# Kernel optimization log

Measured on AMD Instinct MI355X. Metric: run time of the kernel, lower is better.

## Reference

```python
"""Hybrid decoder trunk: 4 layers, each with parallel token mixers merged by per-channel sigmoid gates, plus a squared-ReLU MLP.

Mixer A is a multi-scale causal pooling mixer (PoolFormer style). Mixer B is native sparse attention (NSA style) with compressed, selected-block and sliding-window branches.

Input x: (BATCH, SEQ, D_MODEL) float32. Output: (BATCH, SEQ, D_MODEL).
"""
import jax, jax.numpy as jnp
from jax import lax
import numpy as np

D_MODEL = 1024
BATCH = 8
SEQ = 4096
DEPTH = 4

POOL_WINDOWS = (2, 4, 8, 16)
POOL_GROUPS = len(POOL_WINDOWS)
POOL_WIDTH = D_MODEL // 2
POOL_GW = POOL_WIDTH // POOL_GROUPS
N_HEADS = 16
HEAD_DIM = 64
N_KV_GROUPS = 2
HPG = N_HEADS // N_KV_GROUPS
NSA_WIDTH = N_HEADS * HEAD_DIM
KV_WIDTH = N_KV_GROUPS * HEAD_DIM
CMP_LEN = 32
CMP_STRIDE = 16
CMP_HIDDEN = 256
SEL_BLOCK = 64
N_SEL = 16
WINDOW = 512
Q_BLOCK = 64
SEL_BONUS = 1e4
NEG_INF = -1e30
ROPE_THETA = 10000.0
D_FF = 4 * D_MODEL
RMS_EPS = 1e-6
IN_SIZES = (POOL_WIDTH, NSA_WIDTH, KV_WIDTH, KV_WIDTH, KV_WIDTH, KV_WIDTH, KV_WIDTH, KV_WIDTH, 3 * N_HEADS, 2 * D_MODEL)
N_IN = sum(IN_SIZES)
IN_SPLITS = tuple(int(v) for v in np.cumsum(IN_SIZES)[:-1])


def rms_norm(x, g):
    xf = x.astype(jnp.float32)
    y = xf * lax.rsqrt(jnp.mean(xf * xf, axis=-1, keepdims=True) + RMS_EPS)
    return (y * g.astype(jnp.float32)).astype(x.dtype)


def rope_tables(pos):
    inv = ROPE_THETA ** (-jnp.arange(0, HEAD_DIM, 2, dtype=jnp.float32) / HEAD_DIM)
    ang = pos.astype(jnp.float32)[:, None] * inv[None, :]
    ang = jnp.concatenate([ang, ang], axis=-1)
    return jnp.cos(ang), jnp.sin(ang)


def apply_rope(x, cos, sin):
    x1, x2 = jnp.split(x, 2, axis=-1)
    rot = jnp.concatenate([-x2, x1], axis=-1)
    y = x.astype(jnp.float32) * cos[:, None, :] + rot.astype(jnp.float32) * sin[:, None, :]
    return y.astype(x.dtype)


def masked_softmax(s, mask):
    s = jnp.where(mask, s.astype(jnp.float32), NEG_INF)
    return jnp.where(mask, jax.nn.softmax(s, axis=-1), 0.0)


def pool_mixer(u, w_pool, pool_scale):
    B, S, _ = u.shape
    uf = u.astype(jnp.float32)
    csum = jnp.pad(jnp.cumsum(uf, axis=1), ((0, 0), (1, 0), (0, 0)))
    t = jnp.arange(S)
    diffs = []
    for g, w in enumerate(POOL_WINDOWS):
        c = csum[:, :, g * POOL_GW:(g + 1) * POOL_GW]
        upper = c[:, 1:]
        lower = jnp.pad(c, ((0, 0), (w - 1, 0), (0, 0)))[:, :S]
        count = jnp.minimum(t + 1, w).astype(jnp.float32)[None, :, None]
        diffs.append((upper - lower) / count - uf[:, :, g * POOL_GW:(g + 1) * POOL_GW])
    d = jnp.stack(diffs, axis=2)
    y = jnp.einsum('bsgc,gcd->bsgd', d, w_pool.astype(jnp.float32)).reshape(B, S, POOL_WIDTH)
    return (y * pool_scale.astype(jnp.float32)).astype(u.dtype)


def compress(k, pe, w1, w2):
    B, S, G, dh = k.shape
    r = CMP_LEN // CMP_STRIDE
    n_chunks = S // CMP_STRIDE
    n_cmp = n_chunks - r + 1
    ch = k.reshape(B, n_chunks, CMP_STRIDE, G, dh)
    blocks = jnp.concatenate([ch[:, j:j + n_cmp] for j in range(r)], axis=2)
    blocks = blocks + pe[None, None, :, None, :]
    flat = blocks.transpose(0, 1, 3, 2, 4).reshape(B, n_cmp, G, CMP_LEN * dh)
    return jax.nn.gelu(flat @ w1) @ w2


def nsa_mixer(q, kc, vc, ks, vs, kw, vw, g_nsa, pe_k, pe_v, w_ck1, w_ck2, w_cv1, w_cv2):
    B, S = q.shape[:2]
    G, dh = N_KV_GROUPS, HEAD_DIM
    cos, sin = rope_tables(jnp.arange(S))
    q = apply_rope(q.reshape(B, S, N_HEADS, dh), cos, sin).reshape(B, S, G, HPG, dh)
    ks = apply_rope(ks.reshape(B, S, G, dh), cos, sin)
    kw = apply_rope(kw.reshape(B, S, G, dh), cos, sin)
    vs = vs.reshape(B, S, G, dh)
    vw = vw.reshape(B, S, G, dh)
    k_cmp = compress(kc.reshape(B, S, G, dh), pe_k, w_ck1, w_ck2)
    v_cmp = compress(vc.reshape(B, S, G, dh), pe_v, w_cv1, w_cv2)
    n_cmp = k_cmp.shape[1]
    cmp_start = jnp.arange(n_cmp) * CMP_STRIDE
    cmp_end = cmp_start + CMP_LEN - 1
    ccos, csin = rope_tables(cmp_end)
    k_cmp = apply_rope(k_cmp, ccos, csin)
    n_slc = S // SEL_BLOCK
    k_blk = ks.reshape(B, n_slc, SEL_BLOCK, G, dh).transpose(0, 3, 1, 2, 4)
    v_blk = vs.reshape(B, n_slc, SEL_BLOCK, G, dh).transpose(0, 3, 1, 2, 4)
    slc_start = jnp.arange(n_slc) * SEL_BLOCK
    slc_idx = jnp.arange(n_slc)
    overlap = ((cmp_start[:, None] <= slc_start[None, :] + SEL_BLOCK - 1)
               & (cmp_end[:, None] >= slc_start[None, :])).astype(jnp.float32)
    n_pick = min(N_SEL, n_slc)
    gather_blocks = jax.vmap(jax.vmap(lambda kb, i: kb[i]))
    win_len = Q_BLOCK + WINDOW - 1
    kw_pad = jnp.pad(kw, ((0, 0), (WINDOW - 1, 0), (0, 0), (0, 0)))
    vw_pad = jnp.pad(vw, ((0, 0), (WINDOW - 1, 0), (0, 0), (0, 0)))
    scale = HEAD_DIM ** -0.5
    gates = jax.nn.sigmoid(g_nsa.astype(jnp.float32)).reshape(B, S, G, HPG, 3)

    def block(s0):
        t = s0 + jnp.arange(Q_BLOCK)
        qb = lax.dynamic_slice_in_dim(q, s0, Q_BLOCK, axis=1)
        gb = lax.dynamic_slice_in_dim(gates, s0, Q_BLOCK, axis=1)
        s_c = jnp.einsum('bqghd,bngd->bghqn', qb, k_cmp) * scale
        p_c = masked_softmax(s_c, cmp_end[None, :] <= t[:, None])
        o_c = jnp.einsum('bghqn,bngd->bqghd', p_c, v_cmp)
        imp = jnp.einsum('bghqn,nj->bgqj', p_c, overlap)
        causal = slc_start[None, :] <= t[:, None]
        cur = t // SEL_BLOCK
        forced = causal & ((slc_idx[None, :] == 0) | (slc_idx[None, :] >= cur[:, None] - 1))
        score = jnp.where(forced, SEL_BONUS, jnp.where(causal, imp, NEG_INF))
        top_v, idx = lax.top_k(score, n_pick)
        sel_ok = top_v > 0.5 * NEG_INF
        idx_flat = idx.reshape(B, G, Q_BLOCK * n_pick)
        k_sel = gather_blocks(k_blk, idx_flat).reshape(B, G, Q_BLOCK, n_pick * SEL_BLOCK, dh)
        v_sel = gather_blocks(v_blk, idx_flat).reshape(B, G, Q_BLOCK, n_pick * SEL_BLOCK, dh)
        key_pos = idx[..., None] * SEL_BLOCK + jnp.arange(SEL_BLOCK)
        ok = (sel_ok[..., None] & (key_pos <= t[:, None, None])).reshape(B, G, Q_BLOCK, n_pick * SEL_BLOCK)
        s_s = jnp.einsum('bqghd,bgqkd->bghqk', qb, k_sel) * scale
        p_s = masked_softmax(s_s, ok[:, :, None])
        o_s = jnp.einsum('bghqk,bgqkd->bqghd', p_s, v_sel)
        kwb = lax.dynamic_slice_in_dim(kw_pad, s0, win_len, axis=1)
        vwb = lax.dynamic_slice_in_dim(vw_pad, s0, win_len, axis=1)
        kpos = s0 - (WINDOW - 1) + jnp.arange(win_len)
        wmask = (kpos[None, :] <= t[:, None]) & (kpos[None, :] > t[:, None] - WINDOW) & (kpos[None, :] >= 0)
        s_w = jnp.einsum('bqghd,bkgd->bghqk', qb, kwb) * scale
        p_w = masked_softmax(s_w, wmask)
        o_w = jnp.einsum('bghqk,bkgd->bqghd', p_w, vwb)
        o = gb[..., 0:1] * o_c + gb[..., 1:2] * o_s + gb[..., 2:3] * o_w
        return o.reshape(B, Q_BLOCK, NSA_WIDTH)

    out = lax.map(block, jnp.arange(S // Q_BLOCK) * Q_BLOCK)
    return out.transpose(1, 0, 2, 3).reshape(B, S, NSA_WIDTH)


def setup_inputs(seed: int = 0) -> dict:
    key = jax.random.key(seed)
    ks = jax.random.split(key, 20)
    f32 = jnp.float32

    def nrm(k, shape, fan_in):
        return jax.random.normal(k, shape, f32) * (fan_in ** -0.5)

    return {
        'x': jax.random.normal(ks[0], (BATCH, SEQ, D_MODEL), f32),
        'norm_mix': 1.0 + 0.05 * jax.random.normal(ks[1], (DEPTH, D_MODEL), f32),
        'w_in': nrm(ks[2], (DEPTH, D_MODEL, N_IN), D_MODEL),
        'w_pool': nrm(ks[3], (DEPTH, POOL_GROUPS, POOL_GW, POOL_GW), POOL_GW),
        'pool_scale': 1.0 + 0.1 * jax.random.normal(ks[4], (DEPTH, POOL_WIDTH), f32),
        'pe_k': 0.1 * jax.random.normal(ks[5], (DEPTH, CMP_LEN, HEAD_DIM), f32),
        'pe_v': 0.1 * jax.random.normal(ks[6], (DEPTH, CMP_LEN, HEAD_DIM), f32),
        'w_ck1': nrm(ks[7], (DEPTH, CMP_LEN * HEAD_DIM, CMP_HIDDEN), CMP_LEN * HEAD_DIM),
        'w_ck2': nrm(ks[8], (DEPTH, CMP_HIDDEN, HEAD_DIM), CMP_HIDDEN),
        'w_cv1': nrm(ks[9], (DEPTH, CMP_LEN * HEAD_DIM, CMP_HIDDEN), CMP_LEN * HEAD_DIM),
        'w_cv2': nrm(ks[10], (DEPTH, CMP_HIDDEN, HEAD_DIM), CMP_HIDDEN),
        'w_proj_pool': nrm(ks[11], (DEPTH, POOL_WIDTH, D_MODEL), POOL_WIDTH),
        'w_proj_nsa': nrm(ks[12], (DEPTH, NSA_WIDTH, D_MODEL), NSA_WIDTH),
        'w_out': nrm(ks[13], (DEPTH, D_MODEL, D_MODEL), D_MODEL),
        'norm_mlp': 1.0 + 0.05 * jax.random.normal(ks[14], (DEPTH, D_MODEL), f32),
        'w_ff1': nrm(ks[15], (DEPTH, D_MODEL, D_FF), D_MODEL),
        'w_ff2': nrm(ks[16], (DEPTH, D_FF, D_MODEL), D_FF),
        'norm_final': 1.0 + 0.05 * jax.random.normal(ks[17], (D_MODEL,), f32),
    }


def reference(x, norm_mix, w_in, w_pool, pool_scale, pe_k, pe_v, w_ck1, w_ck2, w_cv1, w_cv2,
              w_proj_pool, w_proj_nsa, w_out, norm_mlp, w_ff1, w_ff2, norm_final):
    for l in range(DEPTH):
        h = rms_norm(x, norm_mix[l])
        proj = h @ w_in[l]
        u, q, kc, vc, ksl, vsl, kwn, vwn, g_nsa, g_merge = jnp.split(proj, IN_SPLITS, axis=-1)
        y_pool = pool_mixer(u, w_pool[l], pool_scale[l])
        y_nsa = nsa_mixer(q, kc, vc, ksl, vsl, kwn, vwn, g_nsa, pe_k[l], pe_v[l],
                          w_ck1[l], w_ck2[l], w_cv1[l], w_cv2[l]).astype(x.dtype)
        g_a, g_b = jnp.split(jax.nn.sigmoid(g_merge.astype(jnp.float32)).astype(x.dtype), 2, axis=-1)
        merged = g_a * (y_pool @ w_proj_pool[l]) + g_b * (y_nsa @ w_proj_nsa[l])
        x = x + merged @ w_out[l]
        h = rms_norm(x, norm_mlp[l])
        x = x + jnp.square(jax.nn.relu(h @ w_ff1[l])) @ w_ff2[l]
    return rms_norm(x, norm_final)
```

## Files before the change

kernel.hip:

```cpp
#include <hip/hip_runtime.h>
#include <hip/hip_cooperative_groups.h>
#include <cstdio>
#include <cstdint>
#include <cmath>
namespace cg = cooperative_groups;
namespace pg8 {
#define PG8_LAS __attribute__((address_space(3)))
typedef unsigned short bf16_t;
typedef short bf16x8 __attribute__((ext_vector_type(8)));
typedef float f32x4 __attribute__((ext_vector_type(4)));
typedef unsigned u32x4 __attribute__((ext_vector_type(4)));
constexpr int BM = 256, BK = 64, HALF = 128, HTB = HALF * BK * 2  , STAGE_BYTES = 8 * HTB, NXCD = 8, WGM = 8;

__host__ __device__ __forceinline__ int lds_byte(int r, int c) { const int st = (r >> 4) * 2 + (c >> 5), rr = r & 15, cc = c & 31, ob = rr * 64 + cc * 2; return st * 1024 + (ob ^ (((ob >> 9) & 1) << 5)); }
__host__ __device__ __forceinline__ void stage_rc(int b, int& R, int& C) { const int st = b / 1024, sb = b % 1024, swz = sb ^ (((sb >> 9) & 1) << 5); R = (st >> 1) * 16 + swz / 64; C = (st & 1) * 32 + (swz % 64) / 2; }
__host__ __device__ __forceinline__ int perm32(int rho) { const int n = rho >> 4, i = rho & 15; return 8 * (i >> 2) + 4 * n + (i & 3); }

struct Unit { int pm, pn; };
struct Gemm { const bf16_t* A; const bf16_t* Bt; int M, N, K, lda; };

struct StaticOrder {
    int nM, nN, nwg, G, c;
    __host__ __device__ void init(int M, int N, int G_, int c_) { nM = M / BM; nN = N / BM; nwg = nM * nN; G = G_; c = c_; }
    __host__ __device__ bool next(int i, Unit& u) const {
// ... 234 lines not shown
    return v;
}
__device__ __forceinline__ float sigmoidf_(float x) { return __builtin_amdgcn_rcpf(1.0f + __builtin_amdgcn_exp2f(-1.4426950408889634f * x)); }
__device__ __forceinline__ f32x4 sigmoid4(f32x4 v) { return (f32x4){sigmoidf_(v[0]), sigmoidf_(v[1]), sigmoidf_(v[2]), sigmoidf_(v[3])}; }
__device__ __forceinline__ float gelu_tanh(float x) {
    const float y = 0.7978845608028654f * (x + 0.044715f * x * x * x);
    const float e = __builtin_amdgcn_exp2f(2.0f * 1.4426950408889634f * y);
    const float th = 1.0f - 2.0f * __builtin_amdgcn_rcpf(1.0f + e);
    return 0.5f * x * (1.0f + th);
}
__device__ __forceinline__ void store8(bf16_t* dst, f32x4 v0, f32x4 v1) {
    u32x4 w; w.x = cvt_pk_bf16(v0[0], v0[1]); w.y = cvt_pk_bf16(v0[2], v0[3]); w.z = cvt_pk_bf16(v1[0], v1[1]); w.w = cvt_pk_bf16(v1[2], v1[3]);
    *(u32x4*)dst = w;
}

template <class Op, bool RS = false> struct EpiP {
    static constexpr bool PERM = true, AFTER_DRAIN = false; Op op; const float* ss;
    __device__ __forceinline__ void operator()(const f32x4 (&acc)[2][2][4][2], const Unit& u, int wr, int wc, int fr, int fq) const {
#pragma unroll
        for (int ai = 0; ai < 2; ++ai) {
            const int row0 = u.pm * 256 + ai * 128 + wr * 64 + fr; float r[4] = {1.0f, 1.0f, 1.0f, 1.0f};
            if (RS) { f32x4 t[4][4];
#pragma unroll
                for (int m = 0; m < 4; ++m) { const f32x4* sp = (const f32x4*)(ss + (size_t)(row0 + m * 16) * 16);
#pragma unroll
                    for (int k = 0; k < 4; ++k) t[m][k] = sp[k]; }
#pragma unroll
                for (int m = 0; m < 4; ++m) { const f32x4 q = (t[m][0] + t[m][1]) + (t[m][2] + t[m][3]); r[m] = 1.0f / sqrtf(((q.x + q.y) + (q.z + q.w)) * (1.0f / 1024.0f) + 1e-6f); } }
            typename Op::Pre pre[4][2];
#pragma unroll
            for (int m = 0; m < 4; ++m)
#pragma unroll
                for (int bj = 0; bj < 2; ++bj) pre[m][bj] = op.load(u.pn, row0 + m * 16, bj * 128 + wc * 32 + 8 * fq);
#pragma unroll
            for (int m = 0; m < 4; ++m)
#pragma unroll
                for (int bj = 0; bj < 2; ++bj) op.apply(u.pn, row0 + m * 16, bj * 128 + wc * 32 + 8 * fq, acc[ai][bj][m][0] * r[m], acc[ai][bj][m][1] * r[m], pre[m][bj]);
        }
    }
};
struct EpiResid {
    static constexpr bool PERM = true, AFTER_DRAIN = false; bf16_t* xb; float* ss;
    __device__ __forceinline__ void operator()(const f32x4 (&acc)[2][2][4][2], const Unit& u, int wr, int wc, int fr, int fq) const {
// ... 5 lines not shown
            for (int m = 0; m < 4; ++m)
#pragma unroll
                for (int bj = 0; bj < 2; ++bj) xv[m][bj] = *(const u32x4*)(xb + (size_t)(row0 + m * 16) * 1024 + col0 + bj * 128);
#pragma unroll
            for (int m = 0; m < 4; ++m) { const int row = row0 + m * 16; float sq = 0.f;
#pragma unroll
                for (int bj = 0; bj < 2; ++bj) { const size_t o = (size_t)row * 1024 + col0 + bj * 128; const u32x4 x = xv[m][bj];
                    const f32x4 v0 = (f32x4){bflo(x.x), bfhi(x.x), bflo(x.y), bfhi(x.y)} + acc[ai][bj][m][0], v1 = (f32x4){bflo(x.z), bfhi(x.z), bflo(x.w), bfhi(x.w)} + acc[ai][bj][m][1];
                    store8(xb + o, v0, v1);
                    sq += ((v0.x * v0.x + v0.y * v0.y) + (v0.z * v0.z + v0.w * v0.w)) + ((v1.x * v1.x + v1.y * v1.y) + (v1.z * v1.z + v1.w * v1.w)); }
                sq += __shfl_xor(sq, 16); sq += __shfl_xor(sq, 32);
                if (fq == 0) ss[(size_t)row * 16 + u.pn * 4 + wc] = sq; }
        }
    }
};
struct NoPre {};
struct OpProj { unsigned char* ws; typedef NoPre Pre;
    __device__ __forceinline__ Pre load(int, int, int) const { return Pre{}; }
    __device__ __forceinline__ void apply(int pn, int row, int lc, f32x4 v0, f32x4 v1, const Pre&) const {
        size_t off; bool sig = false;
        if (pn < 2) off = WS_U + ((size_t)row * 512 + pn * 256 + lc) * 2;
        else if (pn < 6) off = WS_Q + ((size_t)row * 1024 + (pn - 2) * 256 + lc) * 2;
        else if (pn < 9) { const int c = lc & 127, g = c >> 6, dh = c & 63, b = row >> 12, t = row & 4095;
            off = WS_KC + (size_t)((pn - 6) * 2 + (lc >> 7)) * (8 * MiB) + (((size_t)((b * 2 + g) * 4096 + t)) * 64 + dh) * 2; }
        else if (pn == 9) { if (lc >= 64) return; off = WS_GNSA + ((size_t)row * 64 + lc) * 2; sig = true; }
        else {
            v0 = sigmoid4(v0); v1 = sigmoid4(v1); u32x2 w;
            w.x = (unsigned)(v0[0] * 255.0f + 0.5f) | ((unsigned)(v0[1] * 255.0f + 0.5f) << 8) | ((unsigned)(v0[2] * 255.0f + 0.5f) << 16) | ((unsigned)(v0[3] * 255.0f + 0.5f) << 24);
            w.y = (unsigned)(v1[0] * 255.0f + 0.5f) | ((unsigned)(v1[1] * 255.0f + 0.5f) << 8) | ((unsigned)(v1[2] * 255.0f + 0.5f) << 16) | ((unsigned)(v1[3] * 255.0f + 0.5f) << 24);
            *(u32x2*)(ws + WS_GM + (size_t)row * 2048 + (pn - 10) * 256 + lc) = w; return; }
        if (sig) { v0 = sigmoid4(v0); v1 = sigmoid4(v1); }
        store8((bf16_t*)(ws + off), v0, v1);
    } };
struct OpBf16 { bf16_t* O; int ld; typedef NoPre Pre;
    __device__ __forceinline__ Pre load(int, int, int) const { return Pre{}; }
    __device__ __forceinline__ void apply(int pn, int row, int lc, f32x4 v0, f32x4 v1, const Pre&) const { store8(O + (size_t)row * ld + pn * 256 + lc, v0, v1); } };
struct OpCmp1 { bf16_t* H; const float* bias; struct Pre { f32x4 b0, b1; };
    __device__ __forceinline__ Pre load(int, int, int lc) const { return Pre{*(const f32x4*)(bias + lc), *(const f32x4*)(bias + lc + 4)}; }
    __device__ __forceinline__ void apply(int pn, int row, int lc, f32x4 v0, f32x4 v1, const Pre& p) const {
// ... 48 lines not shown
    float tv[32];
#pragma unroll
    for (int i = 0; i < 32; ++i) tv[i] = f(k0 + 2 * i + (lane >> 5), n0 + (lane & 31));
#pragma unroll
    for (int i = 0; i < 32; ++i) scr[(2 * i + (lane >> 5)) * 33 + (lane & 31)] = tv[i];
    LDS_WAIT(); asm volatile("" ::: "memory");
    const int c = lane & 7;
#pragma unroll
    for (int j = 0; j < 4; ++j) { const int n = (lane >> 3) + 8 * j; const LAS float* s = scr + (8 * c) * 33 + n;
        u32x4 o; o.x = cvt_pk_bf16(s[0 * 33], s[1 * 33]); o.y = cvt_pk_bf16(s[2 * 33], s[3 * 33]); o.z = cvt_pk_bf16(s[4 * 33], s[5 * 33]); o.w = cvt_pk_bf16(s[6 * 33], s[7 * 33]);
        *(u32x4*)(WT + (size_t)(n0 + n) * K + k0 + 8 * c) = o; }
    LDS_WAIT(); asm volatile("" ::: "memory");
}
struct FPlain { const float* W; int N; __device__ __forceinline__ float operator()(int k, int n) const { return W[(size_t)k * N + n]; } };
struct FWin { const float* W; const float* gk; __device__ __forceinline__ float operator()(int k, int p) const {
    int src; if (p < 2352) src = p; else if (p < 2560) src = -1; else src = p - 208; return src < 0 ? 0.f : W[(size_t)k * NIN + src] * gk[k]; } };
struct FPlainG { const float* W; int N; const float* gk; __device__ __forceinline__ float operator()(int k, int n) const { return W[(size_t)k * N + n] * gk[k]; } };
struct FPool { const float* W; const float* sc; __device__ __forceinline__ float operator()(int j, int k) const {
    return ((k >> 7) == (j >> 7)) ? W[(k >> 7) * 16384 + (k & 127) * 128 + (j & 127)] * sc[j] : 0.f; } };

__device__ __forceinline__ void rms_row_out(const bf16_t* xrow, const float* g, float* orow, int lane) {
    const u32x2* xr = (const u32x2*)xrow + lane; const f32x4* gr = (const f32x4*)g + lane;
    f32x4 v[4]; float s = 0.f;
#pragma unroll
    for (int j = 0; j < 4; ++j) { const u32x2 w = xr[64 * j]; v[j] = (f32x4){bflo(w.x), bfhi(w.x), bflo(w.y), bfhi(w.y)}; s += (v[j].x * v[j].x + v[j].y * v[j].y) + (v[j].z * v[j].z + v[j].w * v[j].w); }
    const float r = 1.0f / sqrtf(wave_sum(s) * (1.0f / 1024.0f) + 1e-6f);
    f32x4* o = (f32x4*)orow + lane;
#pragma unroll
    for (int j = 0; j < 4; ++j) { const f32x4 gg = gr[64 * j]; o[64 * j] = (v[j] * r) * gg; }
}
struct Ctx { LAS unsigned char* lds; unsigned char* ws; int tid, lane, wave, G, bx, gw, NGW; };
// ... 27 lines not shown
        conv_tile(FPlain{AIN(a, 10) + (size_t)l * 256 * 64, 64}, (bf16_t*)(wl + W_CV2), 256, (r % 2) * 32, (r / 2) * 64, scr, C.lane);
    }
    { float* cb = (float*)(ws + WS_CBIAS);
      for (int it = C.gw; it < DEPTH * 512; it += C.NGW) { const int l = it >> 9, kv = (it >> 8) & 1, n = it & 255; const float* pe = AIN(a, kv ? 6 : 5) + (size_t)l * 2048; const float* w1 = AIN(a, kv ? 9 : 7) + (size_t)l * 2048 * 256;
          float s = 0.f; for (int kk = C.lane; kk < 2048; kk += 64) s += pe[kk] * w1[(size_t)kk * 256 + n];
          s = wave_sum(s); if (C.lane == 0) cb[it] = s; } }
    { const float* x = AIN(a, 0); bf16_t* XB = (bf16_t*)(ws + WS_XN); float* SS = (float*)(ws + WS_SS); const int lane = C.lane;
      for (int m = C.gw; m < MTOK; m += C.NGW) {
        const f32x4* xr = (const f32x4*)(x + (size_t)m * 1024) + lane; u32x2* o8 = (u32x2*)(XB + (size_t)m * 1024) + lane; float sq = 0.f;
#pragma unroll
        for (int j = 0; j < 4; ++j) { const f32x4 v = xr[64 * j]; sq += (v.x * v.x + v.y * v.y) + (v.z * v.z + v.w * v.w); u32x2 w; w.x = cvt_pk_bf16(v.x, v.y); w.y = cvt_pk_bf16(v.z, v.w); o8[64 * j] = w; }
        sq = wave_sum(sq); if (lane < 16) SS[(size_t)m * 16 + lane] = (lane == 0) ? sq : 0.f;
      } }
}

__device__ __forceinline__ constexpr int PIperm(int p) { return (p & ~12) | ((p & 8) >> 1) | ((p & 4) << 1); }
__device__ __forceinline__ void vt_tile(const bf16_t* src, bf16_t* dst, int lane) {
    unsigned pk[32];
#pragma unroll
    for (int pos = 0; pos < 64; pos += 2) { const int kv0 = PIperm(pos); const unsigned lo = src[kv0 * 64 + lane], hi = src[(kv0 + 1) * 64 + lane]; pk[pos >> 1] = lo | (hi << 16); }
    u32x4* d = (u32x4*)(dst + lane * 64);
#pragma unroll
    for (int j = 0; j < 8; ++j) d[j] = (u32x4){pk[4 * j], pk[4 * j + 1], pk[4 * j + 2], pk[4 * j + 3]};
}
__device__ __forceinline__ void ph_post(const Ctx& C, bool do_rope, const int pgw, const int pngw, bf16_t* Dbuf) {
    unsigned char* ws = C.ws; const int lane = C.lane;
    const float* rc = (const float*)(ws + WS_ROPEC); const float* rs = (const float*)(ws + WS_ROPES);
    if (do_rope) for (int it = pgw; it < 2 * 16 * 4096 / 8; it += pngw) {
        const int rr = it * 8 + (lane >> 3); bf16_t* base = (bf16_t*)(ws + (rr < 65536 ? WS_KS : WS_KW)); const int r = rr & 65535, t = r & 4095, d0 = (lane & 7) * 4;
        bf16_t* p = base + (size_t)r * 64 + d0; const u32x2 a = *(const u32x2*)p, b = *(const u32x2*)(p + 32);
        const f32x4 c = *(const f32x4*)(rc + t * 32 + d0), s = *(const f32x4*)(rs + t * 32 + d0);
// ... 16 lines not shown
#pragma unroll 8
        for (int k = 0; k < 32; ++k) {
            const int t = t0 + k; const u32x4 v = *(const u32x4*)(up + (size_t)k * 512); UNPK8(x, v);
            const int cnt = (t + 1 < w) ? t + 1 : w; const float inv = 1.0f / (float)cnt; f32x4 d0, d1;
#pragma unroll
            for (int j2 = 0; j2 < 8; ++j2) s[j2] += x[j2];
#pragma unroll
            for (int j2 = 0; j2 < 4; ++j2) { d0[j2] = s[j2] * inv - x[j2]; d1[j2] = s[j2 + 4] * inv - x[j2 + 4]; }
            store8(dp + (size_t)k * 512, d0, d1);
            if (t - w + 1 >= 0) { const u32x4 vo = *(const u32x4*)(up + (ptrdiff_t)(k - w + 1) * 512); UNPK8(y, vo);
#pragma unroll
                for (int j2 = 0; j2 < 8; ++j2) s[j2] -= y[j2]; }
        }
      }
#undef UNPK8
    }
    for (int it = pgw; it < 2048; it += pngw) {
        const int which = it >> 10, ti = it & 1023;
        vt_tile((const bf16_t*)(ws + (which ? WS_VW : WS_VS)) + (size_t)ti * 4096, (bf16_t*)(ws + (which ? WS_VWT : WS_VST)) + (size_t)ti * 4096, lane);
    }
}

__device__ __forceinline__ constexpr int crow_c(int r) { return (r & 3) + 8 * (r >> 2); }
#define MFMA32(a, b, c) __builtin_amdgcn_mfma_f32_32x32x16_bf16((a), (b), (c), 0, 0, 0)
__device__ __forceinline__ void ph_cmp2(const Ctx& C, int l) {
    unsigned char* ws = C.ws; const int lane = C.lane, c = lane & 31, hh = lane >> 5;
    const float* rc = (const float*)(ws + WS_ROPEC); const float* rs = (const float*)(ws + WS_ROPES);
    for (int it = C.bx + C.G * C.wave; it < 256; it += C.G * 8) {
        const int kv = it >> 7, r0 = (it & 127) * 32;
        const bf16_t* hid = (const bf16_t*)(ws + (kv ? WS_HIDV : WS_HIDK)) + (size_t)(r0 + c) * 256 + hh * 8;
        const bf16_t* w2t = (const bf16_t*)(ws + WS_W + (size_t)l * WL_STRIDE + (kv ? W_CV2 : W_CK2)) + hh * 8;
        f32x16 a0 = (f32x16){}, a1 = (f32x16){};
#pragma unroll 4
        for (int ks = 0; ks < 16; ++ks) { const bf16x8 af = *(const bf16x8*)(hid + ks * 16), b0 = *(const bf16x8*)(w2t + (size_t)c * 256 + ks * 16), b1 = *(const bf16x8*)(w2t + (size_t)(c + 32) * 256 + ks * 16);
// ... 7 lines not shown
    }
}

constexpr int AT_KB = 0, AT_VB = 18432, AT_SLAB = 36864, AT_SELM = AT_SLAB + 65536, AT_UNION = AT_SELM + 256, KPITCH = 144;
constexpr float SM_C = 0.125f * 1.4426950408889634f;
__device__ __forceinline__ void qk_tile(LAS const unsigned char* kb, const bf16x8 (&qf)[4], f32x16& p0, f32x16& p1, int lane) {
    LAS const unsigned char* ka = kb + (lane & 31) * KPITCH + (lane >> 5) * 16;
    p0 = (f32x16){}; p1 = (f32x16){};
#pragma unroll
    for (int ks = 0; ks < 4; ++ks) { const bf16x8 a0 = *(LAS const bf16x8*)(ka + ks * 32), a1 = *(LAS const bf16x8*)(ka + 32 * KPITCH + ks * 32);
        p0 = MFMA32(a0, qf[ks], p0); p1 = MFMA32(a1, qf[ks], p1); }
    __builtin_amdgcn_sched_group_barrier(0x100, 8, 0); __builtin_amdgcn_sched_group_barrier(0x008, 8, 0);
}
typedef float f32x2v __attribute__((ext_vector_type(2)));
__device__ __forceinline__ float fmax3(float a, float b, float c) { return fmaxf(fmaxf(a, b), c); }
struct ImpCtx { LAS float* row; float carry, mr0, mr1, mr2, mr3; };
template <bool IMP>
__device__ __forceinline__ void attn_tile(LAS const unsigned char* kb, LAS const unsigned char* vb, const bf16x8 (&qf)[4], float& m, float& l, f32x16& o0, f32x16& o1, int lo, int hi_, int lane, ImpCtx& ic, int T) {
    const int hh = lane >> 5; f32x16 p0, p1;
    qk_tile(kb, qf, p0, p1, lane);
    const bool lane_full = (lo <= 0) && (hi_ >= 63), lane_empty = lo > hi_;
    const bool simple = __all((lane_full || lane_empty) ? 1 : 0) != 0;
    if (!simple) { const int lo2 = lo - 4 * hh, hi2 = hi_ - 4 * hh;
#pragma unroll
        for (int r = 0; r < 16; ++r) { const int c0 = crow_c(r), c1 = c0 + 32; p0[r] = (c0 >= lo2 && c0 <= hi2) ? p0[r] : -INFINITY; p1[r] = (c1 >= lo2 && c1 <= hi2) ? p1[r] : -INFINITY; } }
    float mxa = fmax3(p0[0], p0[1], p1[0]), mxb = fmax3(p0[2], p0[3], p1[1]); mxa = fmax3(mxa, p1[2], p1[3]);
#pragma unroll
    for (int r = 4; r < 16; r += 4) { mxa = fmax3(mxa, p0[r], p0[r + 1]); mxb = fmax3(mxb, p0[r + 2], p0[r + 3]); mxa = fmax3(mxa, p1[r], p1[r + 1]); mxb = fmax3(mxb, p1[r + 2], p1[r + 3]); }
    float mx = fmaxf(mxa, mxb);
    const bool dead = simple && lane_empty;
    if (dead) mx = -INFINITY;
    mx = fmaxf(mx, __shfl_xor(mx, 32));
    const float mx2 = mx * SM_C;
    if (__any((mx2 > m + 8.0f) ? 1 : 0)) {
        const float mn = fmaxf(m, mx2), alpha = __builtin_amdgcn_exp2f(m - mn);
        l *= alpha; m = mn; if (IMP) ic.carry *= alpha;
#pragma unroll
        for (int r = 0; r < 16; ++r) { o0[r] *= alpha; o1[r] *= alpha; }
    }
    const float neg = dead ? -INFINITY : -m;
    float sa = 0.f, sb = 0.f;
#pragma unroll
    for (int r = 0; r < 16; r += 2) {
        p0[r] = __builtin_amdgcn_exp2f(__builtin_fmaf(p0[r], SM_C, neg)); p0[r + 1] = __builtin_amdgcn_exp2f(__builtin_fmaf(p0[r + 1], SM_C, neg));
        p1[r] = __builtin_amdgcn_exp2f(__builtin_fmaf(p1[r], SM_C, neg)); p1[r + 1] = __builtin_amdgcn_exp2f(__builtin_fmaf(p1[r + 1], SM_C, neg));
        sa += p0[r] + p0[r + 1]; sb += p1[r] + p1[r + 1];
    }
    l += sa + sb;
    if (IMP) {
        float g4[8], last[8], oth[8];
#pragma unroll
        for (int i = 0; i < 8; ++i) { const int r0 = 4 * (i & 3); if (i < 4) { g4[i] = (p0[r0] + p0[r0 + 1]) + (p0[r0 + 2] + p0[r0 + 3]); last[i] = p0[r0 + 3]; } else { g4[i] = (p1[r0] + p1[r0 + 1]) + (p1[r0 + 2] + p1[r0 + 3]); last[i] = p1[r0 + 3]; } }
#pragma unroll
        for (int i = 0; i < 8; ++i) oth[i] = __shfl_xor(last[i], 32);
#pragma unroll
        for (int i = 0; i < 8; ++i) { const float add = hh ? oth[i] : (i ? oth[i > 0 ? i - 1 : 0] : ic.carry); ic.row[16 * T + 2 * i + hh] = g4[i] + add; }
        ic.carry = oth[7];
        ic.mr0 = (T == 0) ? m : ic.mr0; ic.mr1 = (T == 1) ? m : ic.mr1; ic.mr2 = (T == 2) ? m : ic.mr2; ic.mr3 = (T == 3) ? m : ic.mr3;
    }
    bf16x8 pf[4];
#pragma unroll
    for (int s = 0; s < 2; ++s) {
        u32x4 w0, w1;
        w0.x = cvt_pk_bf16(p0[8 * s + 0], p0[8 * s + 1]); w0.y = cvt_pk_bf16(p0[8 * s + 2], p0[8 * s + 3]); w0.z = cvt_pk_bf16(p0[8 * s + 4], p0[8 * s + 5]); w0.w = cvt_pk_bf16(p0[8 * s + 6], p0[8 * s + 7]);
        w1.x = cvt_pk_bf16(p1[8 * s + 0], p1[8 * s + 1]); w1.y = cvt_pk_bf16(p1[8 * s + 2], p1[8 * s + 3]); w1.z = cvt_pk_bf16(p1[8 * s + 4], p1[8 * s + 5]); w1.w = cvt_pk_bf16(p1[8 * s + 6], p1[8 * s + 7]);
        pf[s] = __builtin_bit_cast(bf16x8, w0); pf[2 + s] = __builtin_bit_cast(bf16x8, w1);
    }
    LAS const unsigned char* va = vb + (lane & 31) * KPITCH + hh * 16;
#pragma unroll
    for (int ts = 0; ts < 4; ++ts) {
        const bf16x8 v0 = *(LAS const bf16x8*)(va + ts * 32), v1 = *(LAS const bf16x8*)(va + 32 * KPITCH + ts * 32);
        o0 = MFMA32(v0, pf[ts], o0); o1 = MFMA32(v1, pf[ts], o1);
    }
    __builtin_amdgcn_sched_group_barrier(0x100, 8, 1); __builtin_amdgcn_sched_group_barrier(0x008, 8, 1);
}
template <int MODE>
__device__ __forceinline__ void run_branch(LAS unsigned char* lds, const unsigned char* Kg, const unsigned char* Vg, unsigned long long tiles, const bf16x8 (&qf)[4],
                                           float& m, float& l, f32x16& o0, f32x16& o1, int cur, int tq, int nvalid, unsigned long long selm, int tid, int lane, ImpCtx& ic) {
    const int soff = (tid >> 3) * KPITCH + (tid & 7) * 16;
    unsigned long long rem = tiles;
    int T = __ffsll(rem) - 1; rem &= rem - 1;
    u32x4 kr = *(const u32x4*)(Kg + (size_t)T * 8192 + tid * 16), vr = *(const u32x4*)(Vg + (size_t)T * 8192 + tid * 16);
    *(LAS u32x4*)(lds + AT_KB + soff) = kr; *(LAS u32x4*)(lds + AT_VB + soff) = vr;
    __syncthreads();
    int bi = 0;
    for (;;) {
        const bool more = rem != 0ull;
        const int Tn = more ? (__ffsll(rem) - 1) : T; rem &= rem - 1;
        kr = *(const u32x4*)(Kg + (size_t)Tn * 8192 + tid * 16); vr = *(const u32x4*)(Vg + (size_t)Tn * 8192 + tid * 16);
        int lo, hi_;
        if (MODE == 0) { lo = 0; hi_ = nvalid - 64 * T - 1; }
        else if (MODE == 1) { const bool sb = ((selm >> T) & 1ull) != 0; lo = sb ? 0 : 1; hi_ = sb ? (T < cur ? 63 : tq) : 0; }
        else { lo = (T == cur - 8) ? tq + 1 : 0; hi_ = (T == cur) ? tq : 63; }
        attn_tile<MODE == 0>(lds + AT_KB + bi * 9216, lds + AT_VB + bi * 9216, qf, m, l, o0, o1, lo, hi_, lane, ic, T);
        *(LAS u32x4*)(lds + AT_KB + (bi ^ 1) * 9216 + soff) = kr; *(LAS u32x4*)(lds + AT_VB + (bi ^ 1) * 9216 + soff) = vr;
        __syncthreads();
        if (!more) break;
        T = Tn; bi ^= 1;
    }
}
__device__ __forceinline__ void ph_attn(const Ctx& C, size_t yoff) {
    unsigned char* ws = C.ws; LAS unsigned char* lds = C.lds; const int tid = C.tid, lane = C.lane, w = C.wave, q = lane & 31, hh = lane >> 5;
    bf16_t* Q = (bf16_t*)(ws + WS_Q); const bf16_t* GN = (const bf16_t*)(ws + WS_GNSA);
    LAS float* slab = (LAS float*)(lds + AT_SLAB); LAS unsigned long long* selmp = (LAS unsigned long long*)(lds + AT_SELM); LAS unsigned* unionp = (LAS unsigned*)(lds + AT_UNION);
    const int vcu = (C.G % 8 == 0) ? (C.bx % 8) * (C.G / 8) + C.bx / 8 : C.bx;
    for (int it = vcu; it < 2048; it += C.G) {
        int bg, qb;
        if (C.G == 256) { const int i = it >> 8, v = it & 255, s = v & 15; bg = v >> 4; qb = 32 * (i >> 1) + ((i & 1) ? 31 - s : s); }
        else { bg = it & 15; qb = it >> 4; }
// ... 8 lines not shown
          for (int ks = 0; ks < 2; ++ks) { const f32x4 c0 = *(const f32x4*)(rcp + ks * 16), c1 = *(const f32x4*)(rcp + ks * 16 + 4), s0 = *(const f32x4*)(rsp + ks * 16), s1 = *(const f32x4*)(rsp + ks * 16 + 4);
              const u32x4 xa = __builtin_bit_cast(u32x4, qf[ks]), xb = __builtin_bit_cast(u32x4, qf[ks + 2]);
              const float x1[8] = {bflo(xa.x), bfhi(xa.x), bflo(xa.y), bfhi(xa.y), bflo(xa.z), bfhi(xa.z), bflo(xa.w), bfhi(xa.w)}, x2[8] = {bflo(xb.x), bfhi(xb.x), bflo(xb.y), bfhi(xb.y), bflo(xb.z), bfhi(xb.z), bflo(xb.w), bfhi(xb.w)};
              const float cc[8] = {c0[0], c0[1], c0[2], c0[3], c1[0], c1[1], c1[2], c1[3]}, sn[8] = {s0[0], s0[1], s0[2], s0[3], s1[0], s1[1], s1[2], s1[3]};
              float y1[8], y2[8];
#pragma unroll
              for (int i = 0; i < 8; ++i) { y1[i] = x1[i] * cc[i] - x2[i] * sn[i]; y2[i] = x2[i] * cc[i] + x1[i] * sn[i]; }
              u32x4 oa, ob; oa.x = cvt_pk_bf16(y1[0], y1[1]); oa.y = cvt_pk_bf16(y1[2], y1[3]); oa.z = cvt_pk_bf16(y1[4], y1[5]); oa.w = cvt_pk_bf16(y1[6], y1[7]);
              ob.x = cvt_pk_bf16(y2[0], y2[1]); ob.y = cvt_pk_bf16(y2[2], y2[3]); ob.z = cvt_pk_bf16(y2[4], y2[5]); ob.w = cvt_pk_bf16(y2[6], y2[7]);
              qf[ks] = __builtin_bit_cast(bf16x8, oa); qf[ks + 2] = __builtin_bit_cast(bf16x8, ob); } }
        const float gc = bf2f(GN[tokrow * 64 + h * 3 + 0]), gs = bf2f(GN[tokrow * 64 + h * 3 + 1]), gwn = bf2f(GN[tokrow * 64 + h * 3 + 2]);
        if (tid == 0) { unionp[0] = 0u; unionp[1] = 0u; }
        const int nvalid = (t >= 31) ? ((t - 15) >> 4) : 0; const int nvmax = (t0 + 16) >> 4; const int ntile = (nvmax + 63) >> 6;
        const unsigned char* CKg = ws + WS_CK + (size_t)bg * 32768; const unsigned char* CVg = ws + WS_CVT + (size_t)bg * 32768;
        float m = -1e30f, l = 0.f; f32x16 o0 = (f32x16){}, o1 = (f32x16){};
        ImpCtx ic; ic.row = slab + (w * 32 + q) * 64; ic.carry = 0.f; ic.mr0 = ic.mr1 = ic.mr2 = ic.mr3 = -1e30f;
        run_branch<0>(lds, CKg, CVg, (1ull << ntile) - 1ull, qf, m, l, o0, o1, cur, tq, nvalid, 0ull, tid, lane, ic);
        l += __shfl_xor(l, 32);
        const float invl = (l > 0.f) ? 1.0f / l : 0.f;
        f32x16 out0 = o0 * (gc * invl), out1 = o1 * (gc * invl);
        {
#pragma unroll
          for (int T = 0; T < 4; ++T) if (T < ntile) { const float mrT = (T == 0) ? ic.mr0 : (T == 1) ? ic.mr1 : (T == 2) ? ic.mr2 : ic.mr3; const float f = __builtin_amdgcn_exp2f(mrT - m) * invl;
#pragma unroll
              for (int i = 0; i < 8; ++i) ic.row[16 * T + 2 * i + hh] *= f; }
          __syncthreads(); }
#pragma unroll 1
        for (int qq = 0; qq < 4; ++qq) {
            const int qi = 4 * w + qq, J = lane; float v = 0.f;
#pragma unroll
            for (int w2 = 0; w2 < 8; ++w2) v += slab[(w2 * 32 + qi) * 64 + J];
            const bool cand = (J >= 1) && (J <= cur - 2);
            if (!cand) v = -1.0f;
            bool selc = cand;
            if (cur - 2 > 13) { int cnt = 0; const int vb = __float_as_int(v);
#pragma unroll 8
                for (int j2 = 0; j2 < 64; ++j2) { const float vj = __int_as_float(__builtin_amdgcn_readlane(vb, j2)); cnt += ((vj > v) || (vj == v && j2 < J)) ? 1 : 0; }
                selc = cand && (cnt < 13); }
            const bool forced = (J <= cur) && (J == 0 || J >= cur - 1);
            const unsigned long long mk = __ballot((selc || forced) ? 1 : 0);
            if (lane == 0) { selmp[qi] = mk; atomicOr((unsigned*)&unionp[0], (unsigned)mk); atomicOr((unsigned*)&unionp[1], (unsigned)(mk >> 32)); }
        }
        __syncthreads();
        const unsigned long long selm = selmp[q];
        const unsigned ulo = __builtin_amdgcn_readfirstlane(unionp[0]), uhi = __builtin_amdgcn_readfirstlane(unionp[1]);
        const unsigned long long uni = ((unsigned long long)uhi << 32) | ulo;
        m = -1e30f; l = 0.f; o0 = (f32x16){}; o1 = (f32x16){};
        run_branch<1>(lds, ws + WS_KS + (size_t)bg * 524288, ws + WS_VST + (size_t)bg * 524288, uni, qf, m, l, o0, o1, cur, tq, 0, selm, tid, lane, ic);
        { l += __shfl_xor(l, 32); const float f = gs / l; out0 += o0 * f; out1 += o1 * f; }
        m = -1e30f; l = 0.f; o0 = (f32x16){}; o1 = (f32x16){};
        { const int j0 = cur - 8 > 0 ? cur - 8 : 0; const unsigned long long wm = ((cur == 63) ? ~0ull : ((1ull << (cur + 1)) - 1ull)) & ~((1ull << j0) - 1ull);
          run_branch<2>(lds, ws + WS_KW + (size_t)bg * 524288, ws + WS_VWT + (size_t)bg * 524288, wm, qf, m, l, o0, o1, cur, tq, 0, 0ull, tid, lane, ic); }
        { l += __shfl_xor(l, 32); const float f = gwn / l; out0 += o0 * f; out1 += o1 * f; }
#pragma unroll
        for (int i = 0; i < 4; ++i) {
            u32x2 a0, a1; a0.x = cvt_pk_bf16(out0[4 * i], out0[4 * i + 1]); a0.y = cvt_pk_bf16(out0[4 * i + 2], out0[4 * i + 3]); a1.x = cvt_pk_bf16(out1[4 * i], out1[4 * i + 1]); a1.y = cvt_pk_bf16(out1[4 * i + 2], out1[4 * i + 3]);
            bf16_t* yp = (bf16_t*)((unsigned char*)qp + yoff); *(u32x2*)(yp + 8 * i + 4 * hh) = a0; *(u32x2*)(yp + 32 + 8 * i + 4 * hh) = a1;
        }
    }
}

constexpr int NPHASE = 8 * DEPTH + 3;
#ifndef ONLY_MASK
#define ONLY_MASK 0xffff
#endif
#define HAS(k) ((ONLY_MASK >> (k)) & 1)
__global__ void __launch_bounds__(512, 2) mega_fwd(Args a) {
// ... 19 lines not shown
        const int l = C.bx >> 3; unsigned char* wl = ws + WS_W + (size_t)l * WL_STRIDE;
        EpiP<OpBf16> E{OpBf16{(bf16_t*)(ws + WS_PPF) + (size_t)l * 1024 * 512, 512}, nullptr};
        run_gemm(C.lds, (const bf16_t*)(wl + W_PP), 512, (const bf16_t*)(wl + W_POOL), 1024, 512, 512, E, 8, C.bx & 7);
    }
    SEAM();
    for (int l = 0; l < DEPTH; ++l) {
        const float* xin = (l == 0) ? AIN(a, 0) : X;
        unsigned char* wl = ws + WS_W + (size_t)l * WL_STRIDE;
        if (HAS(1) && IN_PH()) {
            EpiP<OpProj, true> E{OpProj{ws}, (const float*)(ws + WS_SS)};
            run_gemm(C.lds, (const bf16_t*)(ws + WS_XN), 1024, (const bf16_t*)(wl + W_IN), MTOK, NPAD, 1024, E, C.G, C.bx);
        }
        SEAM();
        if (IN_PH()) {
            const int ncc = (C.G >= 64) ? 32 : 0;
            if (HAS(2) && (ncc == 0 || C.bx >= ncc)) ph_post(C, true, (C.bx - ncc) * 8 + C.wave, (C.G - ncc) * 8, (bf16_t*)X);
            FRESH(); wl = ws + WS_W + (size_t)l * WL_STRIDE;
            if (HAS(4) && (ncc == 0 || C.bx < 16)) { EpiP<OpCmp1> E{OpCmp1{(bf16_t*)(ws + WS_HIDK), (const float*)(ws + WS_CBIAS) + l * 512}, nullptr}; run_gemm(C.lds, (const bf16_t*)(ws + WS_KC), 1024, (const bf16_t*)(wl + W_CK1), 4096, 256, 2048, E, ncc ? 16 : C.G, C.bx); }
            FRESH(); wl = ws + WS_W + (size_t)l * WL_STRIDE;
            if (HAS(5) && (ncc == 0 || (C.bx >= 16 && C.bx < 32))) { EpiP<OpCmp1> E{OpCmp1{(bf16_t*)(ws + WS_HIDV), (const float*)(ws + WS_CBIAS) + l * 512 + 256}, nullptr}; run_gemm(C.lds, (const bf16_t*)(ws + WS_VC), 1024, (const bf16_t*)(wl + W_CV1), 4096, 256, 2048, E, ncc ? 16 : C.G, ncc ? C.bx - 16 : C.bx); }
        }
        SEAM();
        wl = ws + WS_W + (size_t)l * WL_STRIDE;
        if (IN_PH()) {
            FRESH();
            if (HAS(6)) ph_cmp2(C, l);
        }
        SEAM();
        if (HAS(7) && IN_PH()) ph_attn(C, 0);
        SEAM();
        wl = ws + WS_W + (size_t)l * WL_STRIDE;
// ... 52 lines not shown
```

Measured before the change: 7.663 ms.

## Fuse RoPE and V transpose into projection epilogue; recompute compressed importance separately

The input-projection GEMM epilogue now applies RoPE to the selected and window keys by pairing rotated halves through a permuted weight column layout. It also writes V directly in the transposed, permuted tile layout. This removes the separate RoPE and vt_tile transpose work from the post phase, and ph_post is now called with its flag set to false. The importance scores for the compressed branch are no longer accumulated inside the online-softmax attention tile. They are recomputed afterwards in a separate pass over the compressed keys using the final max and normaliser. This trades an extra QK pass for a simpler hot loop and fewer registers, while the scattered transposed V stores in the epilogue may be poorly coalesced.

```diff
diff --git a/kernel.hip b/kernel.hip
--- a/kernel.hip
+++ b/kernel.hip
@@ -3,6 +3,7 @@
 #include <cstdio>
 #include <cstdint>
 #include <cmath>
+#include <type_traits>
 namespace cg = cooperative_groups;
 namespace pg8 {
 #define PG8_LAS __attribute__((address_space(3)))
@@ -272,6 +273,8 @@
     *(u32x4*)dst = w;
 }
 
+template <class T, class = void> struct has_pair : std::false_type {};
+template <class T> struct has_pair<T, std::void_t<decltype(T::HAS_PAIR)>> : std::true_type {};
 template <class Op, bool RS = false> struct EpiP {
     static constexpr bool PERM = true, AFTER_DRAIN = false; Op op; const float* ss;
     __device__ __forceinline__ void operator()(const f32x4 (&acc)[2][2][4][2], const Unit& u, int wr, int wc, int fr, int fq) const {
@@ -285,6 +288,10 @@
                     for (int k = 0; k < 4; ++k) t[m][k] = sp[k]; }
 #pragma unroll
                 for (int m = 0; m < 4; ++m) { const f32x4 q = (t[m][0] + t[m][1]) + (t[m][2] + t[m][3]); r[m] = 1.0f / sqrtf(((q.x + q.y) + (q.z + q.w)) * (1.0f / 1024.0f) + 1e-6f); } }
+            if constexpr (has_pair<Op>::value) { if (op.is_pair(u.pn)) {
+#pragma unroll
+                for (int m = 0; m < 4; ++m) op.apply_pair(row0 + m * 16, wc, fq, acc[ai][0][m][0] * r[m], acc[ai][0][m][1] * r[m], acc[ai][1][m][0] * r[m], acc[ai][1][m][1] * r[m]);
+                continue; } }
             typename Op::Pre pre[4][2];
 #pragma unroll
             for (int m = 0; m < 4; ++m)
@@ -320,15 +327,35 @@
         }
     }
 };
+__device__ __forceinline__ constexpr int PIperm(int p) { return (p & ~12) | ((p & 8) >> 1) | ((p & 4) << 1); }
 struct NoPre {};
-struct OpProj { unsigned char* ws; typedef NoPre Pre;
+struct OpProj { unsigned char* ws; typedef NoPre Pre; static constexpr bool HAS_PAIR = true;
+    __device__ __forceinline__ bool is_pair(int pn) const { return pn == 7; }
+    __device__ __forceinline__ void apply_pair(int row, int wc, int fq, f32x4 a0, f32x4 a1, f32x4 b0, f32x4 b1) const {
+        const unsigned g = wc & 1, d0 = 8 * fq, b = (unsigned)row >> 12, t = row & 4095;
+        const unsigned ro = (t * 32 + d0) * 4;
+        const unsigned ko = (unsigned)((wc >> 1) ? WS_KW : WS_KS) + (((b * 2 + g) * 4096 + t) * 64 + d0) * 2;
+        { const f32x4 c0 = *(const f32x4*)(ws + WS_ROPEC + ro), s0 = *(const f32x4*)(ws + WS_ROPES + ro);
+          const f32x4 y1 = a0 * c0 - b0 * s0, y2 = b0 * c0 + a0 * s0; u32x2 w1, w2; w1.x = cvt_pk_bf16(y1[0], y1[1]); w1.y = cvt_pk_bf16(y1[2], y1[3]); w2.x = cvt_pk_bf16(y2[0], y2[1]); w2.y = cvt_pk_bf16(y2[2], y2[3]);
+          *(u32x2*)(ws + ko) = w1; *(u32x2*)(ws + ko + 64) = w2; }
+        { const f32x4 c1 = *(const f32x4*)(ws + WS_ROPEC + ro + 16), s1 = *(const f32x4*)(ws + WS_ROPES + ro + 16);
+          const f32x4 y1 = a1 * c1 - b1 * s1, y2 = b1 * c1 + a1 * s1; u32x2 w1, w2; w1.x = cvt_pk_bf16(y1[0], y1[1]); w1.y = cvt_pk_bf16(y1[2], y1[3]); w2.x = cvt_pk_bf16(y2[0], y2[1]); w2.y = cvt_pk_bf16(y2[2], y2[3]);
+          *(u32x2*)(ws + ko + 8) = w1; *(u32x2*)(ws + ko + 72) = w2; }
+    }
     __device__ __forceinline__ Pre load(int, int, int) const { return Pre{}; }
     __device__ __forceinline__ void apply(int pn, int row, int lc, f32x4 v0, f32x4 v1, const Pre&) const {
         size_t off; bool sig = false;
         if (pn < 2) off = WS_U + ((size_t)row * 512 + pn * 256 + lc) * 2;
         else if (pn < 6) off = WS_Q + ((size_t)row * 1024 + (pn - 2) * 256 + lc) * 2;
-        else if (pn < 9) { const int c = lc & 127, g = c >> 6, dh = c & 63, b = row >> 12, t = row & 4095;
-            off = WS_KC + (size_t)((pn - 6) * 2 + (lc >> 7)) * (8 * MiB) + (((size_t)((b * 2 + g) * 4096 + t)) * 64 + dh) * 2; }
+        else if (pn == 6) { const int c = lc & 127, g = c >> 6, dh = c & 63, b = row >> 12, t = row & 4095;
+            off = WS_KC + (size_t)(lc >> 7) * (8 * MiB) + (((size_t)((b * 2 + g) * 4096 + t)) * 64 + dh) * 2; }
+        else if (pn == 8) {
+            const int c = lc & 127, g = c >> 6, dh = c & 63, b = row >> 12, t = row & 4095;
+            bf16_t* vt = (bf16_t*)(ws + ((lc >> 7) ? WS_VWT : WS_VST)) + ((size_t)(b * 2 + g) * 64 + (t >> 6)) * 4096 + dh * 64 + PIperm(t & 63);
+#pragma unroll
+            for (int j = 0; j < 4; ++j) { vt[j * 64] = f2bf(v0[j]); vt[(4 + j) * 64] = f2bf(v1[j]); }
+            return; }
+        else if (pn == 7) return;
         else if (pn == 9) { if (lc >= 64) return; off = WS_GNSA + ((size_t)row * 64 + lc) * 2; sig = true; }
         else {
             v0 = sigmoid4(v0); v1 = sigmoid4(v1); u32x2 w;
@@ -407,7 +434,12 @@
 }
 struct FPlain { const float* W; int N; __device__ __forceinline__ float operator()(int k, int n) const { return W[(size_t)k * N + n]; } };
 struct FWin { const float* W; const float* gk; __device__ __forceinline__ float operator()(int k, int p) const {
-    int src; if (p < 2352) src = p; else if (p < 2560) src = -1; else src = p - 208; return src < 0 ? 0.f : W[(size_t)k * NIN + src] * gk[k]; } };
+    int src;
+    if (p < 1792) src = p;
+    else if (p < 2048) { const int lc = p - 1792, bj = lc >> 7, wc = (lc >> 5) & 3, r = lc & 31;
+        src = ((wc >> 1) ? 2048 : 1792) + (wc & 1) * 64 + bj * 32 + r; }
+    else if (p < 2304) { const int lc = p - 2048; src = (lc < 128) ? 1920 + lc : 2176 + (lc - 128); }
+    else if (p < 2352) src = p; else if (p < 2560) src = -1; else src = p - 208; return src < 0 ? 0.f : W[(size_t)k * NIN + src] * gk[k]; } };
 struct FPlainG { const float* W; int N; const float* gk; __device__ __forceinline__ float operator()(int k, int n) const { return W[(size_t)k * N + n] * gk[k]; } };
 struct FPool { const float* W; const float* sc; __device__ __forceinline__ float operator()(int j, int k) const {
     return ((k >> 7) == (j >> 7)) ? W[(k >> 7) * 16384 + (k & 127) * 128 + (j & 127)] * sc[j] : 0.f; } };
@@ -465,7 +497,6 @@
       } }
 }
 
-__device__ __forceinline__ constexpr int PIperm(int p) { return (p & ~12) | ((p & 8) >> 1) | ((p & 4) << 1); }
 __device__ __forceinline__ void vt_tile(const bf16_t* src, bf16_t* dst, int lane) {
     unsigned pk[32];
 #pragma unroll
@@ -512,10 +543,6 @@
         }
       }
 #undef UNPK8
-    }
-    for (int it = pgw; it < 2048; it += pngw) {
-        const int which = it >> 10, ti = it & 1023;
-        vt_tile((const bf16_t*)(ws + (which ? WS_VW : WS_VS)) + (size_t)ti * 4096, (bf16_t*)(ws + (which ? WS_VWT : WS_VST)) + (size_t)ti * 4096, lane);
     }
 }
 
@@ -553,9 +580,7 @@
 }
 typedef float f32x2v __attribute__((ext_vector_type(2)));
 __device__ __forceinline__ float fmax3(float a, float b, float c) { return fmaxf(fmaxf(a, b), c); }
-struct ImpCtx { LAS float* row; float carry, mr0, mr1, mr2, mr3; };
-template <bool IMP>
-__device__ __forceinline__ void attn_tile(LAS const unsigned char* kb, LAS const unsigned char* vb, const bf16x8 (&qf)[4], float& m, float& l, f32x16& o0, f32x16& o1, int lo, int hi_, int lane, ImpCtx& ic, int T) {
+__device__ __forceinline__ void attn_tile(LAS const unsigned char* kb, LAS const unsigned char* vb, const bf16x8 (&qf)[4], float& m, float& l, f32x16& o0, f32x16& o1, int lo, int hi_, int lane) {
     const int hh = lane >> 5; f32x16 p0, p1;
     qk_tile(kb, qf, p0, p1, lane);
     const bool lane_full = (lo <= 0) && (hi_ >= 63), lane_empty = lo > hi_;
@@ -573,7 +598,7 @@
     const float mx2 = mx * SM_C;
     if (__any((mx2 > m + 8.0f) ? 1 : 0)) {
         const float mn = fmaxf(m, mx2), alpha = __builtin_amdgcn_exp2f(m - mn);
-        l *= alpha; m = mn; if (IMP) ic.carry *= alpha;
+        l *= alpha; m = mn;
 #pragma unroll
         for (int r = 0; r < 16; ++r) { o0[r] *= alpha; o1[r] *= alpha; }
     }
@@ -586,17 +611,6 @@
         sa += p0[r] + p0[r + 1]; sb += p1[r] + p1[r + 1];
     }
     l += sa + sb;
-    if (IMP) {
-        float g4[8], last[8], oth[8];
-#pragma unroll
-        for (int i = 0; i < 8; ++i) { const int r0 = 4 * (i & 3); if (i < 4) { g4[i] = (p0[r0] + p0[r0 + 1]) + (p0[r0 + 2] + p0[r0 + 3]); last[i] = p0[r0 + 3]; } else { g4[i] = (p1[r0] + p1[r0 + 1]) + (p1[r0 + 2] + p1[r0 + 3]); last[i] = p1[r0 + 3]; } }
-#pragma unroll
-        for (int i = 0; i < 8; ++i) oth[i] = __shfl_xor(last[i], 32);
-#pragma unroll
-        for (int i = 0; i < 8; ++i) { const float add = hh ? oth[i] : (i ? oth[i > 0 ? i - 1 : 0] : ic.carry); ic.row[16 * T + 2 * i + hh] = g4[i] + add; }
-        ic.carry = oth[7];
-        ic.mr0 = (T == 0) ? m : ic.mr0; ic.mr1 = (T == 1) ? m : ic.mr1; ic.mr2 = (T == 2) ? m : ic.mr2; ic.mr3 = (T == 3) ? m : ic.mr3;
-    }
     bf16x8 pf[4];
 #pragma unroll
     for (int s = 0; s < 2; ++s) {
@@ -615,7 +629,7 @@
 }
 template <int MODE>
 __device__ __forceinline__ void run_branch(LAS unsigned char* lds, const unsigned char* Kg, const unsigned char* Vg, unsigned long long tiles, const bf16x8 (&qf)[4],
-                                           float& m, float& l, f32x16& o0, f32x16& o1, int cur, int tq, int nvalid, unsigned long long selm, int tid, int lane, ImpCtx& ic) {
+                                           float& m, float& l, f32x16& o0, f32x16& o1, int cur, int tq, int nvalid, unsigned long long selm, int tid, int lane) {
     const int soff = (tid >> 3) * KPITCH + (tid & 7) * 16;
     unsigned long long rem = tiles;
     int T = __ffsll(rem) - 1; rem &= rem - 1;
@@ -631,7 +645,7 @@
         if (MODE == 0) { lo = 0; hi_ = nvalid - 64 * T - 1; }
         else if (MODE == 1) { const bool sb = ((selm >> T) & 1ull) != 0; lo = sb ? 0 : 1; hi_ = sb ? (T < cur ? 63 : tq) : 0; }
         else { lo = (T == cur - 8) ? tq + 1 : 0; hi_ = (T == cur) ? tq : 63; }
-        attn_tile<MODE == 0>(lds + AT_KB + bi * 9216, lds + AT_VB + bi * 9216, qf, m, l, o0, o1, lo, hi_, lane, ic, T);
+        attn_tile(lds + AT_KB + bi * 9216, lds + AT_VB + bi * 9216, qf, m, l, o0, o1, lo, hi_, lane);
         *(LAS u32x4*)(lds + AT_KB + (bi ^ 1) * 9216 + soff) = kr; *(LAS u32x4*)(lds + AT_VB + (bi ^ 1) * 9216 + soff) = vr;
         __syncthreads();
         if (!more) break;
@@ -670,16 +684,30 @@
         const int nvalid = (t >= 31) ? ((t - 15) >> 4) : 0; const int nvmax = (t0 + 16) >> 4; const int ntile = (nvmax + 63) >> 6;
         const unsigned char* CKg = ws + WS_CK + (size_t)bg * 32768; const unsigned char* CVg = ws + WS_CVT + (size_t)bg * 32768;
         float m = -1e30f, l = 0.f; f32x16 o0 = (f32x16){}, o1 = (f32x16){};
-        ImpCtx ic; ic.row = slab + (w * 32 + q) * 64; ic.carry = 0.f; ic.mr0 = ic.mr1 = ic.mr2 = ic.mr3 = -1e30f;
-        run_branch<0>(lds, CKg, CVg, (1ull << ntile) - 1ull, qf, m, l, o0, o1, cur, tq, nvalid, 0ull, tid, lane, ic);
+        run_branch<0>(lds, CKg, CVg, (1ull << ntile) - 1ull, qf, m, l, o0, o1, cur, tq, nvalid, 0ull, tid, lane);
         l += __shfl_xor(l, 32);
         const float invl = (l > 0.f) ? 1.0f / l : 0.f;
         f32x16 out0 = o0 * (gc * invl), out1 = o1 * (gc * invl);
-        {
-#pragma unroll
-          for (int T = 0; T < 4; ++T) if (T < ntile) { const float mrT = (T == 0) ? ic.mr0 : (T == 1) ? ic.mr1 : (T == 2) ? ic.mr2 : ic.mr3; const float f = __builtin_amdgcn_exp2f(mrT - m) * invl;
-#pragma unroll
-              for (int i = 0; i < 8; ++i) ic.row[16 * T + 2 * i + hh] *= f; }
+        { const int soff = (tid >> 3) * KPITCH + (tid & 7) * 16; float carry = 0.f;
+          u32x4 kpre = *(const u32x4*)(CKg + tid * 16);
+          for (int T = 0; T < ntile; ++T) {
+            *(LAS u32x4*)(lds + AT_KB + (T & 1) * 9216 + soff) = kpre;
+            kpre = *(const u32x4*)(CKg + (size_t)((T + 1 < ntile) ? T + 1 : T) * 8192 + tid * 16);
+            __syncthreads();
+            f32x16 p0, p1; qk_tile(lds + AT_KB + (T & 1) * 9216, qf, p0, p1, lane);
+            const int nrel = nvalid - 64 * T - 4 * hh;
+#pragma unroll
+            for (int r = 0; r < 16; ++r) { const int c0 = crow_c(r);
+                p0[r] = (c0 < nrel) ? __builtin_amdgcn_exp2f(p0[r] * SM_C - m) * invl : 0.f; p1[r] = (c0 + 32 < nrel) ? __builtin_amdgcn_exp2f(p1[r] * SM_C - m) * invl : 0.f; }
+            float g4[8], last[8], oth[8];
+#pragma unroll
+            for (int i = 0; i < 8; ++i) { const int r0 = 4 * (i & 3); if (i < 4) { g4[i] = (p0[r0] + p0[r0 + 1]) + (p0[r0 + 2] + p0[r0 + 3]); last[i] = p0[r0 + 3]; } else { g4[i] = (p1[r0] + p1[r0 + 1]) + (p1[r0 + 2] + p1[r0 + 3]); last[i] = p1[r0 + 3]; } }
+#pragma unroll
+            for (int i = 0; i < 8; ++i) oth[i] = __shfl_xor(last[i], 32);
+#pragma unroll
+            for (int i = 0; i < 8; ++i) { const float add = hh ? oth[i] : (i ? oth[i > 0 ? i - 1 : 0] : carry); slab[(w * 32 + q) * 64 + 16 * T + 2 * i + hh] = g4[i] + add; }
+            carry = oth[7];
+          }
           __syncthreads(); }
 #pragma unroll 1
         for (int qq = 0; qq < 4; ++qq) {
@@ -702,11 +730,11 @@
         const unsigned ulo = __builtin_amdgcn_readfirstlane(unionp[0]), uhi = __builtin_amdgcn_readfirstlane(unionp[1]);
         const unsigned long long uni = ((unsigned long long)uhi << 32) | ulo;
         m = -1e30f; l = 0.f; o0 = (f32x16){}; o1 = (f32x16){};
-        run_branch<1>(lds, ws + WS_KS + (size_t)bg * 524288, ws + WS_VST + (size_t)bg * 524288, uni, qf, m, l, o0, o1, cur, tq, 0, selm, tid, lane, ic);
+        run_branch<1>(lds, ws + WS_KS + (size_t)bg * 524288, ws + WS_VST + (size_t)bg * 524288, uni, qf, m, l, o0, o1, cur, tq, 0, selm, tid, lane);
         { l += __shfl_xor(l, 32); const float f = gs / l; out0 += o0 * f; out1 += o1 * f; }
         m = -1e30f; l = 0.f; o0 = (f32x16){}; o1 = (f32x16){};
         { const int j0 = cur - 8 > 0 ? cur - 8 : 0; const unsigned long long wm = ((cur == 63) ? ~0ull : ((1ull << (cur + 1)) - 1ull)) & ~((1ull << j0) - 1ull);
-          run_branch<2>(lds, ws + WS_KW + (size_t)bg * 524288, ws + WS_VWT + (size_t)bg * 524288, wm, qf, m, l, o0, o1, cur, tq, 0, 0ull, tid, lane, ic); }
+          run_branch<2>(lds, ws + WS_KW + (size_t)bg * 524288, ws + WS_VWT + (size_t)bg * 524288, wm, qf, m, l, o0, o1, cur, tq, 0, 0ull, tid, lane); }
         { l += __shfl_xor(l, 32); const float f = gwn / l; out0 += o0 * f; out1 += o1 * f; }
 #pragma unroll
         for (int i = 0; i < 4; ++i) {
@@ -756,7 +784,7 @@
         SEAM();
         if (IN_PH()) {
             const int ncc = (C.G >= 64) ? 32 : 0;
-            if (HAS(2) && (ncc == 0 || C.bx >= ncc)) ph_post(C, true, (C.bx - ncc) * 8 + C.wave, (C.G - ncc) * 8, (bf16_t*)X);
+            if (HAS(2) && (ncc == 0 || C.bx >= ncc)) ph_post(C, false, (C.bx - ncc) * 8 + C.wave, (C.G - ncc) * 8, (bf16_t*)X);
             FRESH(); wl = ws + WS_W + (size_t)l * WL_STRIDE;
             if (HAS(4) && (ncc == 0 || C.bx < 16)) { EpiP<OpCmp1> E{OpCmp1{(bf16_t*)(ws + WS_HIDK), (const float*)(ws + WS_CBIAS) + l * 512}, nullptr}; run_gemm(C.lds, (const bf16_t*)(ws + WS_KC), 1024, (const bf16_t*)(wl + W_CK1), 4096, 256, 2048, E, ncc ? 16 : C.G, C.bx); }
             FRESH(); wl = ws + WS_W + (size_t)l * WL_STRIDE;
```

Result: faster. 7.451 ms (-2.8%).
